# Kernel tuning notes

Hardware: AMD Instinct MI355X
Metric: run time of the kernel (lower is better)

The kernel has to match this reference:

```python
"""Hybrid autoregressive decoder trunk of DEPTH layers. Each layer is one pre-RMSNorm mixer sub-layer in which two token mixers run in parallel on the same normalised input: (A) stick-breaking attention and (B) native sparse attention (compressed / selected / sliding-window branches). Each mixer output is multiplied by a SiLU gate path of its own width, projected up to D_MODEL, and the two are merged by per-channel sigmoid gates computed from the input. One output projection and a residual add follow.
Inputs: x (BATCH, SEQ, D_MODEL) float32; positions (BATCH, SEQ) int32; per-layer weights stacked on a leading DEPTH axis.
Output: (BATCH, SEQ, D_MODEL).
"""
import jax, jax.numpy as jnp
from jax import lax
import numpy as np

D_MODEL = 1024
BATCH = 16
SEQ = 2048
DEPTH = 4

HEAD_DIM = 64
SB_HEADS = 8
SB_WIDTH = SB_HEADS * HEAD_DIM
NSA_HEADS = 8
NSA_KV_HEADS = 2
NSA_GROUP = NSA_HEADS // NSA_KV_HEADS
NSA_WIDTH = NSA_HEADS * HEAD_DIM
NSA_KV_WIDTH = NSA_KV_HEADS * HEAD_DIM
NSA_BRANCHES = 3
CMP_LEN = 32
CMP_STRIDE = 16
CMP_HIDDEN = 256
SEL_BLOCK = 64
SEL_TOP_N = 8
WINDOW = 512
Q_BLOCK = 128
ROPE_THETA = 10000.0
NORM_EPS = 1e-6
FORCED_BONUS = 1e4
NEG_INF = -1e30

IN_SPLITS = (SB_WIDTH, SB_WIDTH, SB_WIDTH, SB_WIDTH,
             NSA_WIDTH,
             NSA_KV_WIDTH, NSA_KV_WIDTH,
             NSA_KV_WIDTH, NSA_KV_WIDTH,
             NSA_KV_WIDTH, NSA_KV_WIDTH,
             NSA_BRANCHES * NSA_HEADS,
             NSA_WIDTH,
             D_MODEL, D_MODEL)
N_IN = 4 * SB_WIDTH + NSA_WIDTH + 6 * NSA_KV_WIDTH + NSA_BRANCHES * NSA_HEADS + NSA_WIDTH + 2 * D_MODEL


def rms_norm(x, g):
    xf = x.astype(jnp.float32)
    y = xf * lax.rsqrt(jnp.mean(xf * xf, axis=-1, keepdims=True) + NORM_EPS)
    return (y * g.astype(jnp.float32)).astype(x.dtype)


def rope(x, pos):
    half = HEAD_DIM // 2
    inv_freq = ROPE_THETA ** (-jnp.arange(half, dtype=jnp.float32) / half)
    ang = pos.astype(jnp.float32)[:, None, :, None] * inv_freq
    cos, sin = jnp.cos(ang), jnp.sin(ang)
    xf = x.astype(jnp.float32)
    x1, x2 = xf[..., :half], xf[..., half:]
    return jnp.concatenate([x1 * cos - x2 * sin, x2 * cos + x1 * sin], axis=-1).astype(x.dtype)


def split_heads(t, n):
    b, l, _ = t.shape
    return t.reshape(b, l, n, HEAD_DIM).transpose(0, 2, 1, 3)


def merge_heads(t):
    b, n, l, d = t.shape
    return t.transpose(0, 2, 1, 3).reshape(b, l, n * d)


def masked_softmax(s, mask):
    return jax.nn.softmax(jnp.where(mask, s.astype(jnp.float32), NEG_INF), axis=-1)


def stick_breaking_attention(q, k, v):
    s_len = q.shape[2]
    scale = HEAD_DIM ** -0.5
    outs = []
    for i in range(s_len // Q_BLOCK):
        end = (i + 1) * Q_BLOCK
        qb = q[:, :, i * Q_BLOCK:end]
        kb, vb = k[:, :, :end], v[:, :, :end]
        z = jnp.einsum('bhqd,bhkd->bhqk', qb, kb).astype(jnp.float32) * scale
        t = i * Q_BLOCK + jnp.arange(Q_BLOCK)
        s = jnp.arange(end)
        mask = s[None, :] < t[:, None]
        log_1m = jnp.where(mask, jax.nn.log_sigmoid(-z), 0.0)
        between = lax.cumsum(log_1m, axis=3, reverse=True) - log_1m
        w = jnp.where(mask, jnp.exp(jax.nn.log_sigmoid(z) + between), 0.0)
        outs.append(jnp.einsum('bhqk,bhkd->bhqd', w.astype(vb.dtype), vb))
    return jnp.concatenate(outs, axis=2)


def compress_blocks(x, idx, pe, w1, b1, w2):
    blocks = x[:, :, idx] + pe
    flat = blocks.reshape(blocks.shape[:3] + (CMP_LEN * HEAD_DIM,))
    return jax.nn.silu(flat @ w1 + b1) @ w2


def nsa_attention(q, k_cmp, v_cmp, k_slc, v_slc, k_win, v_win, branch_gate, pos,
                  k_cmp_norm_g, cmp_pe, cmp_w1, cmp_b1, cmp_w2):
    b, _, s_len, _ = q.shape
    g_n, r_n = NSA_KV_HEADS, NSA_GROUP
    scale = HEAD_DIM ** -0.5
    t = jnp.arange(s_len)
    qg = q.reshape(b, g_n, r_n, s_len, HEAD_DIM)

    n_cmp = (s_len - CMP_LEN) // CMP_STRIDE + 1
    cmp_start = jnp.arange(n_cmp) * CMP_STRIDE
    idx = cmp_start[:, None] + jnp.arange(CMP_LEN)[None, :]
    kc = compress_blocks(k_cmp, idx, cmp_pe[0], cmp_w1[0], cmp_b1[0], cmp_w2[0])
    vc = compress_blocks(v_cmp, idx, cmp_pe[1], cmp_w1[1], cmp_b1[1], cmp_w2[1])
    kc = rope(rms_norm(kc, k_cmp_norm_g), jnp.mean(pos[:, idx].astype(jnp.float32), axis=-1))
    s_cmp = jnp.einsum('bgrqd,bgcd->bgrqc', qg, kc) * scale
    mask_c = (cmp_start + CMP_LEN - 1)[None, :] <= t[:, None]
    p_cmp = masked_softmax(s_cmp, mask_c) * jnp.any(mask_c, axis=-1)[:, None]
    o_cmp = jnp.einsum('bgrqc,bgcd->bgrqd', p_cmp.astype(vc.dtype), vc)

    n_sel = s_len // SEL_BLOCK
    top_n = min(SEL_TOP_N, n_sel)
    sel_start = jnp.arange(n_sel) * SEL_BLOCK
    overlap = ((cmp_start[:, None] < sel_start[None, :] + SEL_BLOCK)
               & (cmp_start[:, None] + CMP_LEN > sel_start[None, :])).astype(jnp.float32)
    imp = jnp.einsum('bgrqc,cj->bgqj', p_cmp, overlap)
    cur = t // SEL_BLOCK
    j = jnp.arange(n_sel)
    forced = (j[None, :] == 0) | (j[None, :] == cur[:, None]) | (j[None, :] == cur[:, None] - 1)
    imp = jnp.where(sel_start[None, :] <= t[:, None],
                    imp + jnp.where(forced, FORCED_BONUS, 0.0), NEG_INF)
    _, sel_idx = lax.top_k(imp, top_n)

    nb = s_len // Q_BLOCK
    q_blocks = qg.reshape(b, g_n, r_n, nb, Q_BLOCK, HEAD_DIM).transpose(3, 0, 1, 2, 4, 5)
    idx_blocks = sel_idx.reshape(b, g_n, nb, Q_BLOCK, top_n).transpose(2, 0, 1, 3, 4)
    pad = ((0, 0), (0, 0), (WINDOW, 0), (0, 0))
    kw_pad, vw_pad = jnp.pad(k_win, pad), jnp.pad(v_win, pad)
    gather = jax.vmap(jax.vmap(lambda arr, ii: arr[ii]))
    n_keys = top_n * SEL_BLOCK

    def block_step(args):
        qb, ib, i = args
        tq = i * Q_BLOCK + jnp.arange(Q_BLOCK)
        tok = (ib[..., None] * SEL_BLOCK + jnp.arange(SEL_BLOCK)).reshape(b, g_n, Q_BLOCK * n_keys)
        ks = gather(k_slc, tok).reshape(b, g_n, Q_BLOCK, n_keys, HEAD_DIM)
        vs = gather(v_slc, tok).reshape(b, g_n, Q_BLOCK, n_keys, HEAD_DIM)
        tok = tok.reshape(b, g_n, Q_BLOCK, n_keys)
        ss = jnp.einsum('bgrqd,bgqkd->bgrqk', qb, ks) * scale
        ps = masked_softmax(ss, (tok <= tq[:, None])[:, :, None])
        o_s = jnp.einsum('bgrqk,bgqkd->bgrqd', ps.astype(vs.dtype), vs)
        kw = lax.dynamic_slice_in_dim(kw_pad, i * Q_BLOCK, WINDOW + Q_BLOCK, axis=2)
        vw = lax.dynamic_slice_in_dim(vw_pad, i * Q_BLOCK, WINDOW + Q_BLOCK, axis=2)
        p = i * Q_BLOCK - WINDOW + jnp.arange(WINDOW + Q_BLOCK)
        mw = (p[None, :] <= tq[:, None]) & (p[None, :] > tq[:, None] - WINDOW) & (p[None, :] >= 0)
        sw = jnp.einsum('bgrqd,bgkd->bgrqk', qb, kw) * scale
        pw = masked_softmax(sw, mw)
        o_w = jnp.einsum('bgrqk,bgkd->bgrqd', pw.astype(vw.dtype), vw)
        return o_s, o_w

    o_slc, o_win = lax.map(block_step, (q_blocks, idx_blocks, jnp.arange(nb)))
    o_slc = o_slc.transpose(1, 2, 3, 0, 4, 5).reshape(b, g_n, r_n, s_len, HEAD_DIM)
    o_win = o_win.transpose(1, 2, 3, 0, 4, 5).reshape(b, g_n, r_n, s_len, HEAD_DIM)

    gates = jax.nn.sigmoid(branch_gate.astype(jnp.float32)).reshape(b, s_len, NSA_BRANCHES, g_n, r_n)
    gates = gates.transpose(2, 0, 3, 4, 1)[..., None]
    o = gates[0] * o_cmp + gates[1] * o_slc + gates[2] * o_win
    return o.transpose(0, 3, 1, 2, 4).reshape(b, s_len, NSA_WIDTH)


def hybrid_layer(x, pos, norm_g, w_in, q_norm_g, k_norm_g, cmp_pe, cmp_w1, cmp_b1, cmp_w2,
                 w_up_a, w_up_b, w_out):
    h = rms_norm(x, norm_g)
    proj = h @ w_in
    (sb_q, sb_k, sb_v, sb_z, n_q, n_kc, n_vc, n_ks, n_vs, n_kw, n_vw,
     n_gate, n_z, gate_a, gate_b) = jnp.split(proj, list(np.cumsum(IN_SPLITS)[:-1]), axis=-1)

    o_a = stick_breaking_attention(split_heads(sb_q, SB_HEADS), split_heads(sb_k, SB_HEADS),
                                   split_heads(sb_v, SB_HEADS))
    y_a = merge_heads(o_a) * jax.nn.silu(sb_z)

    q = rope(rms_norm(split_heads(n_q, NSA_HEADS), q_norm_g), pos)
    k_slc = rope(rms_norm(split_heads(n_ks, NSA_KV_HEADS), k_norm_g[1]), pos)
    k_win = rope(rms_norm(split_heads(n_kw, NSA_KV_HEADS), k_norm_g[2]), pos)
    o_b = nsa_attention(q, split_heads(n_kc, NSA_KV_HEADS), split_heads(n_vc, NSA_KV_HEADS),
                        k_slc, split_heads(n_vs, NSA_KV_HEADS),
                        k_win, split_heads(n_vw, NSA_KV_HEADS),
                        n_gate, pos, k_norm_g[0], cmp_pe, cmp_w1, cmp_b1, cmp_w2)
    y_b = o_b * jax.nn.silu(n_z)

    merged = jax.nn.sigmoid(gate_a) * (y_a @ w_up_a) + jax.nn.sigmoid(gate_b) * (y_b @ w_up_b)
    return (x + merged @ w_out).astype(x.dtype)


def setup_inputs(seed: int = 0) -> dict:
    key = jax.random.key(seed)
    ks = jax.random.split(key, 14)
    f32 = jnp.float32
    x = jax.random.normal(ks[0], (BATCH, SEQ, D_MODEL), f32)
    offsets = jax.random.randint(ks[1], (BATCH, 1), 0, SEQ, dtype=jnp.int32)
    positions = (jnp.arange(SEQ, dtype=jnp.int32)[None, :] + offsets).astype(jnp.int32)
    norm_g = 1.0 + 0.02 * jax.random.normal(ks[2], (DEPTH, D_MODEL), f32)
    w_in = jax.random.normal(ks[3], (DEPTH, D_MODEL, N_IN), f32) * D_MODEL ** -0.5
    q_norm_g = 1.0 + 0.02 * jax.random.normal(ks[4], (DEPTH, HEAD_DIM), f32)
    k_norm_g = 1.0 + 0.02 * jax.random.normal(ks[5], (DEPTH, NSA_BRANCHES, HEAD_DIM), f32)
    cmp_pe = 0.1 * jax.random.normal(ks[6], (DEPTH, 2, CMP_LEN, HEAD_DIM), f32)
    cmp_w1 = jax.random.normal(ks[7], (DEPTH, 2, CMP_LEN * HEAD_DIM, CMP_HIDDEN), f32) * (CMP_LEN * HEAD_DIM) ** -0.5
    cmp_b1 = 0.01 * jax.random.normal(ks[8], (DEPTH, 2, CMP_HIDDEN), f32)
    cmp_w2 = jax.random.normal(ks[9], (DEPTH, 2, CMP_HIDDEN, HEAD_DIM), f32) * CMP_HIDDEN ** -0.5
    w_up_a = jax.random.normal(ks[10], (DEPTH, SB_WIDTH, D_MODEL), f32) * SB_WIDTH ** -0.5
    w_up_b = jax.random.normal(ks[11], (DEPTH, NSA_WIDTH, D_MODEL), f32) * NSA_WIDTH ** -0.5
    w_out = jax.random.normal(ks[12], (DEPTH, D_MODEL, D_MODEL), f32) * D_MODEL ** -0.5
    return {'x': x, 'positions': positions, 'norm_g': norm_g, 'w_in': w_in,
            'q_norm_g': q_norm_g, 'k_norm_g': k_norm_g, 'cmp_pe': cmp_pe,
            'cmp_w1': cmp_w1, 'cmp_b1': cmp_b1, 'cmp_w2': cmp_w2,
            'w_up_a': w_up_a, 'w_up_b': w_up_b, 'w_out': w_out}


def reference(x, positions, norm_g, w_in, q_norm_g, k_norm_g, cmp_pe, cmp_w1, cmp_b1, cmp_w2,
              w_up_a, w_up_b, w_out):
    for layer in range(DEPTH):
        x = hybrid_layer(x, positions, norm_g[layer], w_in[layer], q_norm_g[layer], k_norm_g[layer],
                         cmp_pe[layer], cmp_w1[layer], cmp_b1[layer], cmp_w2[layer],
                         w_up_a[layer], w_up_b[layer], w_out[layer])
    return x
```

## Files before the change

### kernel.hip

```cpp
#include <hip/hip_runtime.h>
#include <hip/hip_cooperative_groups.h>
#include <cstdio>
#include <cstdint>
namespace cg = cooperative_groups;

typedef unsigned short bf16_t;
typedef short bf16x8 __attribute__((ext_vector_type(8)));
typedef float f32x4 __attribute__((ext_vector_type(4)));
typedef float f32x2 __attribute__((ext_vector_type(2)));
typedef unsigned u32x4 __attribute__((ext_vector_type(4)));
typedef unsigned u32x2 __attribute__((ext_vector_type(2)));
typedef __bf16 bf16x2_t __attribute__((ext_vector_type(2)));

#define DI __device__ __forceinline__
#define MFMA16(a, b, c) __builtin_amdgcn_mfma_f32_16x16x32_bf16((a), (b), (c), 0, 0, 0)

constexpr int D_MODEL = 1024, BATCH = 16, SEQ = 2048, DEPTH = 4, NTOK = BATCH * SEQ;
constexpr int N_IN = 5912, NP = 6144, NT_IN = 24;
constexpr int NTHR = 512;
constexpr int LDX = D_MODEL + 64;
constexpr int NCMP = 127;
constexpr float NORM_EPS = 1e-6f;

DI unsigned pk2(float lo, float hi) { f32x2 v = {lo, hi}; bf16x2_t b = __builtin_convertvector(v, bf16x2_t); return __builtin_bit_cast(unsigned, b); }
// ... 117 lines not shown
#pragma unroll
  for (int u = 0; u < 8; ++u) { const int blk = (w & 3) * 8 + u, rg = blk >> 1, kh = blk & 1; off[u] = (unsigned)((rg * 16 + (lane >> 2)) * ld + kh * 32 + (lane & 3) * 8); }
  const int ra = (wa * 8) * 2 * 1024 + (qi * 4 + quad) * 16, rb = (wb * 4) * 2 * 1024 + (qi * 4 + quad) * 16;
  unsigned char* buf0 = lds; unsigned char* buf1 = lds + STAGE_B;
  const int KT = K >> 6;
  g_dma(base, off, 0, buf0, w);
  asm volatile("s_waitcnt vmcnt(0)" ::: "memory");
  __syncthreads();
  for (int kt = 0; kt < KT; kt += 2) {
    g_dma(base, off, (kt + 1) * kstep, buf1, w);
    g_compute(buf0, ra, rb, acc);
    asm volatile("s_waitcnt vmcnt(0)" ::: "memory");
    __syncthreads();
    g_dma(base, off, min(kt + 2, KT - 1) * kstep, buf0, w);
    g_compute(buf1, ra, rb, acc);
    asm volatile("s_waitcnt vmcnt(0)" ::: "memory");
    __syncthreads();
  }
}

DI void zero_acc(f32x4 (&acc)[8][4]) {
#pragma unroll
  for (int i = 0; i < 8; ++i)
#pragma unroll
    for (int j = 0; j < 4; ++j) acc[i][j] = (f32x4){0.f, 0.f, 0.f, 0.f};
}

struct Slot { int xcd, slot; };
DI bool tile_order(const Slot sl, int it, int nN, int& mt, int& nt) {
  const int xcd = sl.xcd, slot = sl.slot, SL = gridDim.x >> 3;
  const int q = slot + it * SL, per = 8 * nN;
  if (q >= 2 * per) return false;
  const int mg = q / per, e = q - mg * per;
  nt = e >> 3; mt = xcd * 16 + mg * 8 + (e & 7);
  return true;
}

DI int inmap(int c) {
  if (c < 1024) return c;
  if (c < 1536) return c + 512;
  if (c < 2048) return c + 512;
  if (c < 2304) return c + 512;
  if (c < 2432) return c + 512;
  if (c < 2560) return c + 640;
  if (c < 3072) return c + 792;
  if (c < 4096) return c + 792;
  if (c < 5120) return c + 792;
  if (c < 5376) return c < 5144 ? c - 1792 : -1;
  if (c < 5888) return c - 4352;
  if (c < 6016) return c - 2944;
  return c - 2816;
}

DI void tr_tile(const float* __restrict__ src, int ld, int K, int k0, int n0, bool use_map, const float* __restrict__ scale, bf16_t* __restrict__ dst, int ldd, float* tile) {
  const int tid = my_tid();
  {
    const int nl = tid & 63, kk = tid >> 6;
    int n = n0 + nl; asm volatile("" : "+v"(n));
    const int sc = use_map ? inmap(n) : n;
#pragma unroll
    for (int r = 0; r < 8; ++r) {
      const int k = k0 + r * 8 + kk;
      float v = 0.f;
      if (sc >= 0) { v = src[(long)k * ld + sc]; if (scale) v *= scale[k]; }
      tile[(r * 8 + kk) * 65 + nl] = v;
    }
  }
  __syncthreads();
  {
    const int nl = tid >> 3, ks = tid & 7;
    unsigned o[4];
#pragma unroll
    for (int e = 0; e < 4; ++e) o[e] = pk2(tile[(ks * 8 + 2 * e) * 65 + nl], tile[(ks * 8 + 2 * e + 1) * 65 + nl]);
    *(u32x4*)(dst + (long)(n0 + nl) * ldd + k0 + ks * 8) = (u32x4){o[0], o[1], o[2], o[3]};
  }
  __syncthreads();
}

DI void tr_job(const float* src, int ld, int K, int N, bool use_map, const float* scale, bf16_t* dst, int ldd, float* tile) {
  const int nk = K >> 6, nn = N >> 6;
  for (int t = blockIdx.x; t < nk * nn; t += gridDim.x) tr_tile(src, ld, K, (t % nk) * 64, (t / nk) * 64, use_map, scale, dst, ldd, tile);
}

DI void convert_weights(const Params& p0, int l, unsigned char* lds) {
  const Params p = relaunder(p0);
  float* tile = (float*)lds;
  tr_job(p.w_in + (long)l * D_MODEL * N_IN, N_IN, D_MODEL, NP, true, p.norm_g + l * D_MODEL, p.wt_in(), LDX, tile);
  for (int kv = 0; kv < 2; ++kv) {
    tr_job(p.cmp_w1 + (long)(l * 2 + kv) * 2048 * 256, 256, 2048, 256, false, nullptr, p.w1t() + (long)kv * 256 * 2048, 2048, tile);
    tr_job(p.cmp_w2 + (long)(l * 2 + kv) * 256 * 64, 64, 256, 64, false, nullptr, p.w2t() + (long)kv * 64 * 256, 256, tile);
  }
  tr_job(p.w_up_a + (long)l * 512 * 1024, 1024, 512, 1024, false, nullptr, p.wupa_t(), 512, tile);
  tr_job(p.w_up_b + (long)l * 512 * 1024, 1024, 512, 1024, false, nullptr, p.wupb_t(), 512, tile);
  tr_job(p.w_out + (long)l * 1024 * 1024, 1024, 1024, 1024, false, nullptr, p.wout_t(), 1024, tile);
}

DI void phase_prologue(const Params& p, unsigned char* lds) {
  const int tid = my_tid();
  convert_weights(p, 0, lds);
  {
    const int lane = tid & 63;
    for (int wi = blockIdx.x * 8 + (tid >> 6); wi < DEPTH * 2 * 16 * 4; wi += gridDim.x * 8) {
      const int jq = wi & 3, kq = (wi >> 2) & 15, it = wi >> 6;
      const float* w1 = p.cmp_w1 + (long)it * 2048 * 256 + (long)kq * 128 * 256 + jq * 64 + lane; const float* pe = p.cmp_pe + (long)it * 2048 + kq * 128;
      float s0 = kq == 0 ? p.cmp_b1[it * 256 + jq * 64 + lane] : 0.f, s1 = 0.f, s2 = 0.f, s3 = 0.f;
#pragma unroll 4
      for (int k = 0; k < 128; k += 4) {
        s0 += pe[k] * w1[(long)k * 256]; s1 += pe[k + 1] * w1[(long)(k + 1) * 256]; s2 += pe[k + 2] * w1[(long)(k + 2) * 256]; s3 += pe[k + 3] * w1[(long)(k + 3) * 256];
      }
      p.b1eff()[(it * 16 + kq) * 256 + jq * 64 + lane] = (s0 + s1) + (s2 + s3);
    }
  }
  if (blockIdx.x == 1 && tid < DEPTH * 3) {
    const int l = tid / 3, br = tid % 3;
    float mq = 0.f, mk = 0.f;
    for (int d = 0; d < 64; ++d) { mq = fmaxf(mq, fabsf(p.q_norm_g[l * 64 + d])); mk = fmaxf(mk, fabsf(p.k_norm_g[(l * 3 + br) * 64 + d])); }
    p.mfix()[l * 4 + br] = 8.f * 1.44269504089f * mq * mk * 1.02f + 0.25f;
  }
  if (blockIdx.x == 0) { for (int i = tid; i < DEPTH * 64; i += NTHR) p.qng()[i] = p.q_norm_g[i]; for (int i = tid; i < DEPTH * 192; i += NTHR) p.kng()[i] = p.k_norm_g[i]; }
  const long gtid = (long)blockIdx.x * NTHR + tid, gn = (long)gridDim.x * NTHR;
  for (long i = gtid; i < (long)NTOK * 32; i += gn) {
    const int f = (int)(i & 31); const long tok = i >> 5;
    const float ang = (float)p.pos[tok] * inv_freq(f);
    float sn, cs; sincos_acc(ang, sn, cs);
    p.cosT()[i] = cs; p.sinT()[i] = sn;
  }
  for (long i = gtid; i < (long)BATCH * 128 * 32; i += gn) {
    const int f = (int)(i & 31); const int c = (int)((i >> 5) & 127); const int b = (int)(i >> 12);
    float cs = 1.f, sn = 0.f;
    if (c < NCMP) {
      float sum = 0.f;
      for (int k = 0; k < 32; ++k) sum += (float)p.pos[b * SEQ + c * 16 + k];
      const float ang = (sum * (1.f / 32.f)) * inv_freq(f);
      sincos_acc(ang, sn, cs);
    }
    p.cosC()[i] = cs; p.sinC()[i] = sn;
  }
  const int lane = tid & 63;
  for (long row = (long)blockIdx.x * 8 + (tid >> 6); row < NTOK; row += (long)gridDim.x * 8) {
    const float* xr = p.x_in + row * D_MODEL; bf16_t* xo = p.xb() + row * LDX;
    float ss = 0.f;
#pragma unroll
    for (int u = 0; u < 4; ++u) {
      const f32x4 v = *(const f32x4*)(xr + u * 256 + lane * 4);
      ss += v[0] * v[0] + v[1] * v[1] + v[2] * v[2] + v[3] * v[3];
      *(u32x2*)(xo + u * 256 + lane * 4) = (u32x2){pk2(v[0], v[1]), pk2(v[2], v[3])};
    }
#pragma unroll
    for (int o = 32; o >= 1; o >>= 1) ss += __shfl_xor(ss, o);
    if (lane < 8) p.part()[row * 16 + lane] = lane == 0 ? ss : 0.f;
  }
}

DI void phaseA_epilogue(const Params& p, int layer, int mt, int nt, const f32x4 (&acc)[8][4], const float* rs_s) {
  const int tid = my_tid(), lane = tid & 63, w = tid >> 6, wa = w >> 2, wb = w & 3, qi = lane & 15, quad = lane >> 4;
  if (nt >= 21) {
    bf16_t* dstb; int nh, head;
    if (nt < 23) { dstb = p.sbvt(); nh = 8; head = (nt - 21) * 4 + wb; } else if (wb < 2) { dstb = p.vst(); nh = 2; head = wb; } else { dstb = p.vwt(); nh = 2; head = wb - 2; }
    const int tok0 = mt * 256, b = tok0 >> 11, s0 = (tok0 & 2047) + wa * 128 + quad * 4;
#pragma unroll
    for (int i = 0; i < 8; ++i) {
      const int tl = wa * 128 + i * 16 + quad * 4;
      const float r0 = rs_s[tl], r1 = rs_s[tl + 1], r2 = rs_s[tl + 2], r3 = rs_s[tl + 3];
#pragma unroll
      for (int j = 0; j < 4; ++j) {
        const int d = j * 16 + qi;
        const f32x4 v = acc[i][j];
        bf16_t* dst = dstb + ((long)(b * nh + head) * 64 + d) * SEQ + s0 + i * 16;
        *(u32x2*)dst = (u32x2){pk2(v[0] * r0, v[1] * r1), pk2(v[2] * r2, v[3] * r3)};
      }
    }
    return;
  }
  const bool headtype = nt < 4 || (nt >= 6 && nt < 10);
#pragma unroll
  for (int j = 0; j < 4; ++j) {
    const int tl = wb * 64 + j * 16 + qi; const long tok = (long)mt * 256 + tl; const int b = (int)(tok >> 11), sq = (int)(tok & 2047);
    const float rs = rs_s[tl];
    if (headtype) {
#pragma unroll
      for (int ih = 0; ih < 2; ++ih) {
        const int hit = wa * 2 + ih;
// ... 84 lines not shown
  const bf16_t* src = (kv ? p.vcr() : p.kcr()) + (long)pair * 256 * 1024 + split * 512;
  const bf16_t* W1 = p.w1t() + (long)kv * 256 * 2048 + split * 512;
  f32x4 acc[8][4]; zero_acc(acc);
  gemm_core(W1, 2048, src, 1024, 512, gl, acc);
  const int tid = my_tid(), lane = tid & 63, w = tid >> 6, wa = w >> 2, wb = w & 3, qi = lane & 15, quad = lane >> 4;
  float* dst = p.hpre() + ((long)(split * 32 + item) * 256) * 256;
#pragma unroll
  for (int i = 0; i < 8; ++i)
#pragma unroll
    for (int j = 0; j < 4; ++j) *(f32x4*)(dst + (long)(wb * 64 + j * 16 + qi) * 256 + wa * 128 + i * 16 + quad * 4) = acc[i][j];
}

DI void phaseB2(const Params& p0, int layer, unsigned char* lds) {
  const Params p = relaunder(p0);
  const int tid = my_tid(), lane = tid & 63, w = tid >> 6, qi = lane & 15, quad = lane >> 4;
  float* bias_s = (float*)lds;
  {
    const float* b1 = p.b1eff() + (long)(layer * 2 + (tid >> 8)) * 16 * 256 + (tid & 255);
    float sacc = 0.f;
#pragma unroll
    for (int kq = 0; kq < 16; ++kq) sacc += b1[kq * 256];
    bias_s[tid] = sacc;
  }
  __syncthreads();
  const int wi = blockIdx.x * 2 + w;
  if (w < 2 && wi < 32 * 16) {
    const int item = wi >> 4, r16 = wi & 15, kv = item & 1, pair = item >> 1;
    const int row = r16 * 16 + qi;
    const bf16_t* W2 = p.w2t() + (long)kv * 64 * 256;
    const float* hp = p.hpre() + ((long)item * 256 + row) * 256 + quad * 8;
    f32x4 o[4];
#pragma unroll
    for (int dt = 0; dt < 4; ++dt) o[dt] = (f32x4){0.f, 0.f, 0.f, 0.f};
#pragma unroll 1
    for (int ksx = 0; ksx < 8; ++ksx) {
      f32x4 h0 = *(const f32x4*)(bias_s + kv * 256 + ksx * 32 + quad * 8), h1 = *(const f32x4*)(bias_s + kv * 256 + ksx * 32 + quad * 8 + 4);
#pragma unroll
      for (int sp = 0; sp < 4; ++sp) { const float* q = hp + (long)sp * 32 * 256 * 256 + ksx * 32; h0 += *(const f32x4*)q; h1 += *(const f32x4*)(q + 4); }
      const bf16x8 hf = mk8((u32x4){pk2(siluf_(h0[0]), siluf_(h0[1])), pk2(siluf_(h0[2]), siluf_(h0[3])), pk2(siluf_(h1[0]), siluf_(h1[1])), pk2(siluf_(h1[2]), siluf_(h1[3]))});
#pragma unroll
      for (int dt = 0; dt < 4; ++dt) {
        const bf16x8 wf = ld8(W2 + (long)(dt * 16 + qi) * 256 + ksx * 32 + quad * 8);
        o[dt] = kv ? MFMA16(hf, wf, o[dt]) : MFMA16(wf, hf, o[dt]);
      }
    }
    const int bg = pair * 2 + (r16 >> 3);
    if (kv == 0) {
      const float* g = p.kng() + (layer * 3 + 0) * 64;
      const int b = bg >> 1, c = (r16 & 7) * 16 + qi;
      float ss = 0.f;
#pragma unroll
      for (int dt = 0; dt < 4; ++dt) ss += o[dt][0] * o[dt][0] + o[dt][1] * o[dt][1] + o[dt][2] * o[dt][2] + o[dt][3] * o[dt][3];
      ss += __shfl_xor(ss, 16); ss += __shfl_xor(ss, 32);
      const float rn = rsqrtf(ss * (1.f / 64.f) + NORM_EPS);
#pragma unroll
      for (int dt = 0; dt < 4; ++dt) { const f32x4 gg = *(const f32x4*)(g + dt * 16 + quad * 4); o[dt] = o[dt] * rn * gg; }
#pragma unroll
      for (int dt = 0; dt < 2; ++dt) {
        const long ti = ((long)b * 128 + c) * 32 + dt * 16 + quad * 4;
        const f32x4 cs = *(const f32x4*)(p.cosC() + ti), sn = *(const f32x4*)(p.sinC() + ti);
        const f32x4 x1 = o[dt], x2 = o[dt + 2];
        o[dt] = x1 * cs - x2 * sn; o[dt + 2] = x2 * cs + x1 * sn;
      }
      bf16_t* dst = p.kc() + ((long)bg * 128 + c) * 64 + quad * 4;
#pragma unroll
      for (int dt = 0; dt < 4; ++dt) {
        u32x2 ov = (u32x2){pk2(o[dt][0], o[dt][1]), pk2(o[dt][2], o[dt][3])};
        if (c >= NCMP) ov = (u32x2){0u, 0u};
        *(u32x2*)(dst + dt * 16) = ov;
      }
    } else {
#pragma unroll
      for (int dt = 0; dt < 4; ++dt) {
        const int c0 = (r16 & 7) * 16 + quad * 4;
        f32x4 v = o[dt];
        if (c0 + 3 >= NCMP) v[3] = 0.f;
        *(u32x2*)(p.vct() + ((long)bg * 64 + dt * 16 + qi) * 128 + c0) = (u32x2){pk2(v[0], v[1]), pk2(v[2], v[3])};
      }
    }
  }
  __syncthreads();
}

DI void sb_attn_wave(const Params& p, int b, int h, int t0, bf16_t* ybase) {
  const int lane = my_tid() & 63, qi = lane & 15, quad = lane >> 4;
  const bf16_t* Q = p.sbq() + (long)(b * 8 + h) * SEQ * 64;
  const bf16_t* K = p.sbk() + (long)(b * 8 + h) * SEQ * 64;
  const bf16_t* Vt = p.sbvt() + (long)(b * 8 + h) * 64 * SEQ;
  const int t = t0 + qi;
  bf16x8 qf[2];
  qf[0] = ld8(Q + (long)t * 64 + quad * 8); qf[1] = ld8(Q + (long)t * 64 + 32 + quad * 8);
  f32x4 o[4];
#pragma unroll
  for (int dt = 0; dt < 4; ++dt) o[dt] = (f32x4){0.f, 0.f, 0.f, 0.f};
  float carry = 0.f;
  const int krow = 8 * (qi >> 2) + (qi & 3);
  const bf16_t* kp0 = K + (long)krow * 64 + quad * 8;
  const bf16_t* vp0 = Vt + (long)qi * SEQ + 8 * quad;
  int kb = t0 & ~31;
  bf16x8 kf[2][2], vf[4];
#pragma unroll
  for (int a = 0; a < 2; ++a) { kf[a][0] = ld8(kp0 + (long)(kb + 4 * a) * 64); kf[a][1] = ld8(kp0 + (long)(kb + 4 * a) * 64 + 32); }
#pragma unroll
  for (int dt = 0; dt < 4; ++dt) vf[dt] = ld8(vp0 + (long)dt * 16 * SEQ + kb);
  for (; kb >= 0; kb -= 32) {
    bf16x8 kn[2][2], vn[4];
    const int kbn = kb >= 32 ? kb - 32 : 0;
#pragma unroll
    for (int a = 0; a < 2; ++a) { kn[a][0] = ld8(kp0 + (long)(kbn + 4 * a) * 64); kn[a][1] = ld8(kp0 + (long)(kbn + 4 * a) * 64 + 32); }
#pragma unroll
    for (int dt = 0; dt < 4; ++dt) vn[dt] = ld8(vp0 + (long)dt * 16 * SEQ + kbn);
    f32x4 s[2];
#pragma unroll
    for (int a = 0; a < 2; ++a) {
      s[a] = MFMA16(kf[a][0], qf[0], ((f32x4){0.f, 0.f, 0.f, 0.f}));
      s[a] = MFMA16(kf[a][1], qf[1], s[a]);
    }
    float L[8], ls[8]; bool val[8];
    float tot = 0.f;
#pragma unroll
    for (int idx = 0; idx < 8; ++idx) {
      const float z = s[idx >> 2][idx & 3] * 0.125f;
      const int key = kb + 8 * quad + idx;
      val[idx] = key < t;
      const float sp = fmaxf(z, 0.f) + __logf(1.f + __expf(-fabsf(z)));
      L[idx] = val[idx] ? -sp : 0.f;
      ls[idx] = z - sp;
      tot += L[idx];
    }
    const float a1 = __shfl_xor(tot, 16), a2 = __shfl_xor(tot, 32), a3 = __shfl_xor(a1, 32);
    const float higher = ((quad ^ 1) > quad ? a1 : 0.f) + ((quad ^ 2) > quad ? a2 : 0.f) + ((quad ^ 3) > quad ? a3 : 0.f);
    float run = carry + higher;
    float wv[8];
#pragma unroll
    for (int idx = 7; idx >= 0; --idx) {
      wv[idx] = val[idx] ? __expf(ls[idx] + run) : 0.f;
      run += L[idx];
    }
    carry += (tot + a1) + (a2 + a3);
    const bf16x8 pf = mk8((u32x4){pk2(wv[0], wv[1]), pk2(wv[2], wv[3]), pk2(wv[4], wv[5]), pk2(wv[6], wv[7])});
#pragma unroll
    for (int dt = 0; dt < 4; ++dt) o[dt] = MFMA16(vf[dt], pf, o[dt]);
    if (__all(carry < -110.f)) break;
#pragma unroll
    for (int a = 0; a < 2; ++a) { kf[a][0] = kn[a][0]; kf[a][1] = kn[a][1]; }
#pragma unroll
    for (int dt = 0; dt < 4; ++dt) vf[dt] = vn[dt];
  }
  const long zo = ((long)b * SEQ + t) * 512 + h * 64 + quad * 4;
  const bf16_t* zp = p.sbz() + zo; bf16_t* yp = ybase + zo;
#pragma unroll
  for (int dt = 0; dt < 4; ++dt) {
    const u32x2 zz = *(const u32x2*)(zp + dt * 16);
    *(u32x2*)(yp + dt * 16) = (u32x2){pk2(o[dt][0] * bflo(zz[0]), o[dt][1] * bfhi(zz[0])), pk2(o[dt][2] * bflo(zz[1]), o[dt][3] * bfhi(zz[1]))};
  }
}

DI void phaseB(const Params& p0, int layer, unsigned char* lds, bool probe) {
  const int NITEM = 128 + BATCH * 8 * 16;
  for (int it = blockIdx.x; it < NITEM; it += gridDim.x) {
    const Params p = relaunder(p0);
    if (it < 128) { compress_partial(p, it, lds); continue; }
    const int i = it - 128, qt = 15 - (i >> 7), bh = i & 127;
    sb_attn_wave(p, bh >> 3, bh & 7, qt * 128 + (my_tid() >> 6) * 16, probe ? p.dummy() : p.sbz());
  }
}

constexpr int NSA_LO_BYTES = 8 * 8192;
constexpr int NSA_KROW = 144, NSA_VROW = 80;
constexpr int NSA_SLOT = 32 * NSA_KROW + 64 * NSA_VROW;
constexpr int NSA_SLOT0 = NSA_LO_BYTES, NSA_BLIST = NSA_SLOT0 + 2 * NSA_SLOT, NSA_UMW = NSA_BLIST + 64 * 4;

struct KVFrag { bf16x8 k[2][2]; bf16x8 v[4]; };
DI void nsa_ldsfrag(KVFrag& f, const unsigned char* slot, int qi, int quad) {
  const int krow = 8 * (qi >> 2) + (qi & 3);
#pragma unroll
  for (int a = 0; a < 2; ++a) { const unsigned char* kp = slot + (krow + 4 * a) * NSA_KROW + quad * 16; f.k[a][0] = mk8(*(const u32x4*)kp); f.k[a][1] = mk8(*(const u32x4*)(kp + 64)); }
#pragma unroll
  for (int dt = 0; dt < 4; ++dt) f.v[dt] = mk8(*(const u32x4*)(slot + 32 * NSA_KROW + (dt * 16 + qi) * NSA_VROW + quad * 16));
}
template <int MODE>
DI void nsa_chunk(const KVFrag& f, int kb, int t, bool selbit, const bf16x8 (&qf)[4][2], f32x4 (&O)[4][4], float (&m)[4], float (&l)[4], int quad, bool online) {
  const float SC = 0.125f * 1.44269504089f;
  bool val[8];
#pragma unroll
  for (int idx = 0; idx < 8; ++idx) {
    const int key = kb + 8 * quad + idx;
    val[idx] = MODE == 0 ? (selbit && key <= t) : (key <= t && key > t - 512);
  }
#pragma unroll
  for (int hh = 0; hh < 4; ++hh) {
    f32x4 s[2];
#pragma unroll
    for (int a = 0; a < 2; ++a) { s[a] = MFMA16(f.k[a][0], qf[hh][0], ((f32x4){0.f, 0.f, 0.f, 0.f})); s[a] = MFMA16(f.k[a][1], qf[hh][1], s[a]); }
    float mn = m[hh];
    if (online) {
      float cm = -1e30f;
#pragma unroll
      for (int idx = 0; idx < 8; ++idx) if (val[idx]) cm = fmaxf(cm, s[idx >> 2][idx & 3] * SC);
      cm = fmaxf(cm, __shfl_xor(cm, 16)); cm = fmaxf(cm, __shfl_xor(cm, 32));
      mn = fmaxf(mn, cm);
      const float alpha = __builtin_amdgcn_exp2f(m[hh] - mn);
      m[hh] = mn; l[hh] *= alpha;
#pragma unroll
      for (int dt = 0; dt < 4; ++dt) O[hh][dt] = O[hh][dt] * alpha;
    }
    float pv[8]; float ps = 0.f;
#pragma unroll
    for (int idx = 0; idx < 8; ++idx) { pv[idx] = val[idx] ? __builtin_amdgcn_exp2f(fmaf(s[idx >> 2][idx & 3], SC, -mn)) : 0.f; ps += pv[idx]; }
    l[hh] += ps;
    const bf16x8 pf = mk8((u32x4){pk2(pv[0], pv[1]), pk2(pv[2], pv[3]), pk2(pv[4], pv[5]), pk2(pv[6], pv[7])});
#pragma unroll
    for (int dt = 0; dt < 4; ++dt) O[hh][dt] = MFMA16(f.v[dt], pf, O[hh][dt]);
  }
}

template <int MODE>
DI void nsa_branch(const bf16_t* __restrict__ Kb, const bf16_t* __restrict__ Vtb, unsigned char* lds, int nb, int t, int cur, unsigned selmask, unsigned umall,
                   const bf16x8 (&qf)[4][2], f32x4 (&O)[4][4], float (&m)[4], float (&l)[4], bool online) {
  const int tid = my_tid(), lane = tid & 63, qi = lane & 15, quad = lane >> 4;
  const int* blist = (const int*)(lds + NSA_BLIST);
  const bool isv = tid >= 256;
  const int t2 = tid & 255;
  const bf16_t* gsrc = isv ? Vtb + (long)(t2 >> 2) * SEQ + (t2 & 3) * 8 : Kb + (long)(t2 >> 3) * 64 + (t2 & 7) * 8;
  const long gmul = isv ? 1 : 64;
  const int ldst = isv ? 32 * NSA_KROW + (t2 >> 2) * NSA_VROW + (t2 & 3) * 16 : (t2 >> 3) * NSA_KROW + (t2 & 7) * 16;
  unsigned char* slot0 = lds + NSA_SLOT0; unsigned char* slot1 = slot0 + NSA_SLOT;
  const int N = 2 * nb;
  auto kbof = [&](int n) { return blist[n >> 1] * 64 + (n & 1) * 32; };
  u32x4 ra = *(const u32x4*)(gsrc + (long)kbof(0) * gmul), rb = *(const u32x4*)(gsrc + (long)kbof(1) * gmul);
// ... 189 lines not shown
}

DI void phaseD(const Params& p0, const Slot sl, int layer, unsigned char* lds) {
  const Params p = relaunder(p0);
  bf16_t* gl = (bf16_t*)lds;
  int mt, nt;
  for (int it = 0; tile_order(sl, it, 4, mt, nt); ++it) {
#pragma unroll 1
    for (int which = 0; which < 2; ++which) {
      const bf16_t* Wg = (which ? p.wupb_t() : p.wupa_t()) + ((long)nt * 256) * 512;
      const bf16_t* Yg = (which ? p.nz() : p.sbz()) + (long)mt * 256 * 512;
      const bf16_t* Gg = which ? p.gb() : p.ga();
      f32x4 acc[8][4]; zero_acc(acc);
      gemm_core(Wg, 512, Yg, 512, 512, gl, acc);
      const int tid = my_tid(), lane = tid & 63, w = tid >> 6, wa = w >> 2, wb = w & 3, qi = lane & 15, quad = lane >> 4;
#pragma unroll
      for (int j = 0; j < 4; ++j) {
        const long tok = (long)mt * 256 + wb * 64 + j * 16 + qi;
#pragma unroll
        for (int i = 0; i < 8; ++i) {
          const long off = tok * 1024 + nt * 256 + wa * 128 + i * 16 + quad * 4;
          const u32x2 xg = *(const u32x2*)(Gg + off);
          const f32x4 v = acc[i][j];
          float o0 = bflo(xg[0]) * v[0], o1 = bfhi(xg[0]) * v[1], o2 = bflo(xg[1]) * v[2], o3 = bfhi(xg[1]) * v[3];
          if (which) { const u32x2 a = *(const u32x2*)(p.merged() + off); o0 += bflo(a[0]); o1 += bfhi(a[0]); o2 += bflo(a[1]); o3 += bfhi(a[1]); }
          *(u32x2*)(p.merged() + off) = (u32x2){pk2(o0, o1), pk2(o2, o3)};
          if ((i & 3) == 3) asm volatile("" ::: "memory");
        }
      }
    }
  }
}

DI void phaseE(const Params& p0, const Slot sl, int layer, unsigned char* lds, const float* xsrc) {
  const Params p = relaunder(p0);
  bf16_t* gl = (bf16_t*)lds;
  int mt, nt;
  for (int it = 0; tile_order(sl, it, 4, mt, nt); ++it) {
    f32x4 acc[8][4]; zero_acc(acc);
    gemm_core(p.wout_t() + ((long)nt * 256) * 1024, 1024, p.merged() + (long)mt * 256 * 1024, 1024, 1024, gl, acc);
    const int tid = my_tid(), lane = tid & 63, w = tid >> 6, wa = w >> 2, wb = w & 3, qi = lane & 15, quad = lane >> 4;
#pragma unroll
    for (int j = 0; j < 4; ++j) {
      const long tok = (long)mt * 256 + wb * 64 + j * 16 + qi;
      float ss = 0.f;
#pragma unroll
      for (int i = 0; i < 8; ++i) {
        const long off = tok * 1024 + nt * 256 + wa * 128 + i * 16 + quad * 4;
        const f32x4 xo = *(const f32x4*)(xsrc + off);
        const f32x4 xn = xo + acc[i][j];
        *(f32x4*)(p.out + off) = xn;
        *(u32x2*)(p.xb() + off + tok * (LDX - D_MODEL)) = (u32x2){pk2(xn[0], xn[1]), pk2(xn[2], xn[3])};
        ss += xn[0] * xn[0] + xn[1] * xn[1] + xn[2] * xn[2] + xn[3] * xn[3];
      }
      ss += __shfl_xor(ss, 16); ss += __shfl_xor(ss, 32);
      if (quad == 0) p.part()[tok * 16 + nt * 2 + wa] = ss;
    }
  }
}

#ifndef STOP_AFTER
#define STOP_AFTER 0
#endif
constexpr int LDS_BYTES = LDS_GEMM_BYTES + 1024;

__global__ void __launch_bounds__(512) hybrid_megakernel(Params p) {
  extern __shared__ __attribute__((aligned(16))) unsigned char lds[];
  cg::grid_group grid = cg::this_grid();
  __shared__ int s_xcc, s_rank, s_ok;
  if (threadIdx.x == 0) {
    const unsigned xcc = (unsigned)__builtin_amdgcn_s_getreg((3 << 11) | 20) & 7u;
    s_xcc = (int)xcc; s_rank = (int)atomicAdd(p.ctl() + xcc, 1u);
  }
  phase_prologue(p, lds);
  grid.sync();
  if (threadIdx.x == 0) {
    int ok = 1;
    for (int i = 0; i < 8; ++i) ok &= (__hip_atomic_load(p.ctl() + i, __ATOMIC_RELAXED, __HIP_MEMORY_SCOPE_AGENT) == (gridDim.x >> 3));
    s_ok = ok;
  }
  __syncthreads();
  const Slot sl = {s_ok ? s_xcc : (int)(blockIdx.x & 7), s_ok ? s_rank : (int)(blockIdx.x >> 3)};
  for (int layer = 0; layer < DEPTH; ++layer) {
    if (layer > 0) { convert_weights(p, layer, lds); grid.sync(); }
    if (STOP_AFTER != 0 && STOP_AFTER == layer * 10) return;
    phaseA(p, sl, layer, lds);
    grid.sync();
#ifdef PROBE_A
    phaseA(p, sl, layer, lds, PROBE_A >= 2 ? PROBE_A : 0);
    grid.sync();
#endif
    if (STOP_AFTER == layer * 10 + 1) return;
#ifdef PROBE_B
    phaseB(p, layer, lds, true);
    grid.sync();
#endif
    phaseB(p, layer, lds, false);
    grid.sync();
    phaseB2(p, layer, lds);
    grid.sync();
    if (STOP_AFTER == layer * 10 + 2) return;
#ifdef PROBE_C
    phaseC(p, layer, lds, true);
    grid.sync();
#endif
    phaseC(p, layer, lds, false);
    grid.sync();
    if (STOP_AFTER == layer * 10 + 3) return;
    phaseD(p, sl, layer, lds);
    grid.sync();
#ifdef PROBE_D
    phaseD(p, sl, layer, lds);
    grid.sync();
#endif
    if (STOP_AFTER == layer * 10 + 4) return;
    if (layer == 0) phaseE(p, sl, layer, lds, p.x_in); else phaseE(p, sl, layer, lds, p.out);
    if (layer + 1 < DEPTH) grid.sync();
    if (STOP_AFTER == layer * 10 + 5) return;
  }
}

extern "C" void kernel_launch(void* const* d_in, const int* in_sizes, int n_in, void* d_out, int out_size,
                              void* d_ws, size_t ws_size, hipStream_t stream) {
  static int grid_blocks = 0;
  if (!grid_blocks) {
    int dev = 0, cus = 0, per_cu = 0;
    (void)hipGetDevice(&dev);
    (void)hipDeviceGetAttribute(&cus, hipDeviceAttributeMultiprocessorCount, dev);
    if (hipFuncSetAttribute((const void*)hybrid_megakernel, hipFuncAttributeMaxDynamicSharedMemorySize, LDS_BYTES) != hipSuccess) fprintf(stderr, "hipFuncSetAttribute(max dynamic LDS) failed\n");
    (void)hipOccupancyMaxActiveBlocksPerMultiprocessor(&per_cu, hybrid_megakernel, NTHR, LDS_BYTES);
    (void)hipGetLastError();
    if (per_cu > 1) per_cu = 1;
    if (per_cu < 1) per_cu = 1;
    grid_blocks = (cus * per_cu) & ~7;
  }
  Params a{};
  a.x_in = (const float*)d_in[0]; a.pos = (const int*)d_in[1]; a.norm_g = (const float*)d_in[2]; a.w_in = (const float*)d_in[3];
  a.q_norm_g = (const float*)d_in[4]; a.k_norm_g = (const float*)d_in[5]; a.cmp_pe = (const float*)d_in[6]; a.cmp_w1 = (const float*)d_in[7];
  a.cmp_b1 = (const float*)d_in[8]; a.cmp_w2 = (const float*)d_in[9]; a.w_up_a = (const float*)d_in[10]; a.w_up_b = (const float*)d_in[11];
  a.w_out = (const float*)d_in[12];
  a.out = (float*)d_out; a.ws = (unsigned char*)d_ws;
  if (WS_NEED > ws_size) { fprintf(stderr, "workspace too small: need %zu have %zu\n", (size_t)WS_NEED, ws_size); return; }
  (void)hipMemsetAsync((unsigned char*)d_ws + OFF_CTL, 0, 256, stream);
  void* args[] = {&a};
  hipError_t e = hipLaunchCooperativeKernel((void*)hybrid_megakernel, dim3(grid_blocks), dim3(NTHR), args, LDS_BYTES, stream);
  if (e != hipSuccess) fprintf(stderr, "cooperative launch failed: %s (grid %d)\n", hipGetErrorString(e), grid_blocks);
}
```

Baseline: 5.652 ms.

## Split weight conversion across phases and triple-buffer stick-breaking K/V loads

Weight conversion for the next layer is split in two. The input, compression and up-projection weights are converted right after phaseE, before the existing grid sync. The output-projection weights are converted at the start of the layer and overlap phaseA without a sync of their own, which removes one grid-wide barrier per layer. The stick-breaking attention loop is restructured to keep three K/V fragment sets in flight, prefetching two chunks ahead instead of one, to better hide global-load latency. This raises register pressure and relies on phaseA not touching wout_t before the following syncs.

```diff
diff --git a/kernel.hip b/kernel.hip
--- a/kernel.hip
+++ b/kernel.hip
@@ -223,22 +223,24 @@
   for (int t = blockIdx.x; t < nk * nn; t += gridDim.x) tr_tile(src, ld, K, (t % nk) * 64, (t / nk) * 64, use_map, scale, dst, ldd, tile);
 }
 
-DI void convert_weights(const Params& p0, int l, unsigned char* lds) {
+DI void convert_weights(const Params& p0, int l, unsigned char* lds, int which) {
   const Params p = relaunder(p0);
   float* tile = (float*)lds;
-  tr_job(p.w_in + (long)l * D_MODEL * N_IN, N_IN, D_MODEL, NP, true, p.norm_g + l * D_MODEL, p.wt_in(), LDX, tile);
-  for (int kv = 0; kv < 2; ++kv) {
-    tr_job(p.cmp_w1 + (long)(l * 2 + kv) * 2048 * 256, 256, 2048, 256, false, nullptr, p.w1t() + (long)kv * 256 * 2048, 2048, tile);
-    tr_job(p.cmp_w2 + (long)(l * 2 + kv) * 256 * 64, 64, 256, 64, false, nullptr, p.w2t() + (long)kv * 64 * 256, 256, tile);
-  }
-  tr_job(p.w_up_a + (long)l * 512 * 1024, 1024, 512, 1024, false, nullptr, p.wupa_t(), 512, tile);
-  tr_job(p.w_up_b + (long)l * 512 * 1024, 1024, 512, 1024, false, nullptr, p.wupb_t(), 512, tile);
-  tr_job(p.w_out + (long)l * 1024 * 1024, 1024, 1024, 1024, false, nullptr, p.wout_t(), 1024, tile);
+  if (which & 1) {
+    tr_job(p.w_in + (long)l * D_MODEL * N_IN, N_IN, D_MODEL, NP, true, p.norm_g + l * D_MODEL, p.wt_in(), LDX, tile);
+    for (int kv = 0; kv < 2; ++kv) {
+      tr_job(p.cmp_w1 + (long)(l * 2 + kv) * 2048 * 256, 256, 2048, 256, false, nullptr, p.w1t() + (long)kv * 256 * 2048, 2048, tile);
+      tr_job(p.cmp_w2 + (long)(l * 2 + kv) * 256 * 64, 64, 256, 64, false, nullptr, p.w2t() + (long)kv * 64 * 256, 256, tile);
+    }
+    tr_job(p.w_up_a + (long)l * 512 * 1024, 1024, 512, 1024, false, nullptr, p.wupa_t(), 512, tile);
+    tr_job(p.w_up_b + (long)l * 512 * 1024, 1024, 512, 1024, false, nullptr, p.wupb_t(), 512, tile);
+  }
+  if (which & 2) tr_job(p.w_out + (long)l * 1024 * 1024, 1024, 1024, 1024, false, nullptr, p.wout_t(), 1024, tile);
 }
 
 DI void phase_prologue(const Params& p, unsigned char* lds) {
   const int tid = my_tid();
-  convert_weights(p, 0, lds);
+  convert_weights(p, 0, lds, 3);
   {
     const int lane = tid & 63;
     for (int wi = blockIdx.x * 8 + (tid >> 6); wi < DEPTH * 2 * 16 * 4; wi += gridDim.x * 8) {
@@ -489,6 +491,48 @@
   __syncthreads();
 }
 
+struct SbFrag { bf16x8 k[2][2]; bf16x8 v[4]; };
+DI void sb_load(SbFrag& f, const bf16_t* __restrict__ kp0, const bf16_t* __restrict__ vp0, int kb) {
+#pragma unroll
+  for (int a = 0; a < 2; ++a) { f.k[a][0] = ld8(kp0 + (long)(kb + 4 * a) * 64); f.k[a][1] = ld8(kp0 + (long)(kb + 4 * a) * 64 + 32); }
+#pragma unroll
+  for (int dt = 0; dt < 4; ++dt) f.v[dt] = ld8(vp0 + (long)dt * 16 * SEQ + kb);
+}
+DI bool sb_chunk(const SbFrag& f, int kb, int t, int quad, const bf16x8 (&qf)[2], f32x4 (&o)[4], float& carry) {
+  f32x4 s[2];
+#pragma unroll
+  for (int a = 0; a < 2; ++a) {
+    s[a] = MFMA16(f.k[a][0], qf[0], ((f32x4){0.f, 0.f, 0.f, 0.f}));
+    s[a] = MFMA16(f.k[a][1], qf[1], s[a]);
+  }
+  float L[8], ls[8]; bool val[8];
+  float tot = 0.f;
+#pragma unroll
+  for (int idx = 0; idx < 8; ++idx) {
+    const float z = s[idx >> 2][idx & 3] * 0.125f;
+    const int key = kb + 8 * quad + idx;
+    val[idx] = key < t;
+    const float sp = fmaxf(z, 0.f) + __logf(1.f + __expf(-fabsf(z)));
+    L[idx] = val[idx] ? -sp : 0.f;
+    ls[idx] = z - sp;
+    tot += L[idx];
+  }
+  const float a1 = __shfl_xor(tot, 16), a2 = __shfl_xor(tot, 32), a3 = __shfl_xor(a1, 32);
+  const float higher = ((quad ^ 1) > quad ? a1 : 0.f) + ((quad ^ 2) > quad ? a2 : 0.f) + ((quad ^ 3) > quad ? a3 : 0.f);
+  float run = carry + higher;
+  float wv[8];
+#pragma unroll
+  for (int idx = 7; idx >= 0; --idx) {
+    wv[idx] = val[idx] ? __expf(ls[idx] + run) : 0.f;
+    run += L[idx];
+  }
+  carry += (tot + a1) + (a2 + a3);
+  const bf16x8 pf = mk8((u32x4){pk2(wv[0], wv[1]), pk2(wv[2], wv[3]), pk2(wv[4], wv[5]), pk2(wv[6], wv[7])});
+#pragma unroll
+  for (int dt = 0; dt < 4; ++dt) o[dt] = MFMA16(f.v[dt], pf, o[dt]);
+  return __all(carry < -110.f);
+}
+
 DI void sb_attn_wave(const Params& p, int b, int h, int t0, bf16_t* ybase) {
   const int lane = my_tid() & 63, qi = lane & 15, quad = lane >> 4;
   const bf16_t* Q = p.sbq() + (long)(b * 8 + h) * SEQ * 64;
@@ -505,54 +549,16 @@
   const bf16_t* kp0 = K + (long)krow * 64 + quad * 8;
   const bf16_t* vp0 = Vt + (long)qi * SEQ + 8 * quad;
   int kb = t0 & ~31;
-  bf16x8 kf[2][2], vf[4];
-#pragma unroll
-  for (int a = 0; a < 2; ++a) { kf[a][0] = ld8(kp0 + (long)(kb + 4 * a) * 64); kf[a][1] = ld8(kp0 + (long)(kb + 4 * a) * 64 + 32); }
-#pragma unroll
-  for (int dt = 0; dt < 4; ++dt) vf[dt] = ld8(vp0 + (long)dt * 16 * SEQ + kb);
-  for (; kb >= 0; kb -= 32) {
-    bf16x8 kn[2][2], vn[4];
-    const int kbn = kb >= 32 ? kb - 32 : 0;
-#pragma unroll
-    for (int a = 0; a < 2; ++a) { kn[a][0] = ld8(kp0 + (long)(kbn + 4 * a) * 64); kn[a][1] = ld8(kp0 + (long)(kbn + 4 * a) * 64 + 32); }
-#pragma unroll
-    for (int dt = 0; dt < 4; ++dt) vn[dt] = ld8(vp0 + (long)dt * 16 * SEQ + kbn);
-    f32x4 s[2];
-#pragma unroll
-    for (int a = 0; a < 2; ++a) {
-      s[a] = MFMA16(kf[a][0], qf[0], ((f32x4){0.f, 0.f, 0.f, 0.f}));
-      s[a] = MFMA16(kf[a][1], qf[1], s[a]);
-    }
-    float L[8], ls[8]; bool val[8];
-    float tot = 0.f;
-#pragma unroll
-    for (int idx = 0; idx < 8; ++idx) {
-      const float z = s[idx >> 2][idx & 3] * 0.125f;
-      const int key = kb + 8 * quad + idx;
-      val[idx] = key < t;
-      const float sp = fmaxf(z, 0.f) + __logf(1.f + __expf(-fabsf(z)));
-      L[idx] = val[idx] ? -sp : 0.f;
-      ls[idx] = z - sp;
-      tot += L[idx];
-    }
-    const float a1 = __shfl_xor(tot, 16), a2 = __shfl_xor(tot, 32), a3 = __shfl_xor(a1, 32);
-    const float higher = ((quad ^ 1) > quad ? a1 : 0.f) + ((quad ^ 2) > quad ? a2 : 0.f) + ((quad ^ 3) > quad ? a3 : 0.f);
-    float run = carry + higher;
-    float wv[8];
-#pragma unroll
-    for (int idx = 7; idx >= 0; --idx) {
-      wv[idx] = val[idx] ? __expf(ls[idx] + run) : 0.f;
-      run += L[idx];
-    }
-    carry += (tot + a1) + (a2 + a3);
-    const bf16x8 pf = mk8((u32x4){pk2(wv[0], wv[1]), pk2(wv[2], wv[3]), pk2(wv[4], wv[5]), pk2(wv[6], wv[7])});
-#pragma unroll
-    for (int dt = 0; dt < 4; ++dt) o[dt] = MFMA16(vf[dt], pf, o[dt]);
-    if (__all(carry < -110.f)) break;
-#pragma unroll
-    for (int a = 0; a < 2; ++a) { kf[a][0] = kn[a][0]; kf[a][1] = kn[a][1]; }
-#pragma unroll
-    for (int dt = 0; dt < 4; ++dt) vf[dt] = vn[dt];
+  SbFrag f0, f1, f2;
+  sb_load(f0, kp0, vp0, kb); sb_load(f1, kp0, vp0, max(kb - 32, 0));
+  while (true) {
+    sb_load(f2, kp0, vp0, max(kb - 64, 0));
+    if (sb_chunk(f0, kb, t, quad, qf, o, carry) || kb < 32) break;
+    sb_load(f0, kp0, vp0, max(kb - 96, 0));
+    if (sb_chunk(f1, kb - 32, t, quad, qf, o, carry) || kb < 64) break;
+    sb_load(f1, kp0, vp0, max(kb - 128, 0));
+    if (sb_chunk(f2, kb - 64, t, quad, qf, o, carry) || kb < 96) break;
+    kb -= 96;
   }
   const long zo = ((long)b * SEQ + t) * 512 + h * 64 + quad * 4;
   const bf16_t* zp = p.sbz() + zo; bf16_t* yp = ybase + zo;
@@ -908,7 +914,7 @@
   __syncthreads();
   const Slot sl = {s_ok ? s_xcc : (int)(blockIdx.x & 7), s_ok ? s_rank : (int)(blockIdx.x >> 3)};
   for (int layer = 0; layer < DEPTH; ++layer) {
-    if (layer > 0) { convert_weights(p, layer, lds); grid.sync(); }
+    if (layer > 0) convert_weights(p, layer, lds, 2);
     if (STOP_AFTER != 0 && STOP_AFTER == layer * 10) return;
     phaseA(p, sl, layer, lds);
     grid.sync();
@@ -941,6 +947,7 @@
 #endif
     if (STOP_AFTER == layer * 10 + 4) return;
     if (layer == 0) phaseE(p, sl, layer, lds, p.x_in); else phaseE(p, sl, layer, lds, p.out);
+    if (layer + 1 < DEPTH) convert_weights(p, layer + 1, lds, 1);
     if (layer + 1 < DEPTH) grid.sync();
     if (STOP_AFTER == layer * 10 + 5) return;
   }
```

After: 5.619 ms. No clear change (-0.6%).
